# Kernel optimization log

Hardware: AMD Instinct MI355X
Metric: run time of the kernel (lower is better)

## Reference

```python
"""Hybrid bidirectional encoder block (parallel head groups, Hymba-style).

One trunk layer: RMSNorm -> single combined input projection whose columns are
partitioned between two head groups that read the same normalised input:
  * group A (16 heads x 64): RWKV-7 time mixing (data-dependent decay, vector-valued
    in-context-learning-rate state update), one forward and one backward scan with
    separate decay / ICLR parameters, summed; per-head GroupNorm + bonus term.
  * group B (16 heads x 64): 2-D neighbourhood attention over the token grid
    (row = t // GRID_W, col = t % GRID_W), clamped min(8, ROWS) x 16 windows with keys /
    values gathered per query grid row, learned per-head 2-D relative position bias.
Each group output is multiplied by its own SiLU gate path (part of the combined
projection), the groups are concatenated and sent through one output projection,
added to the residual. Then a Gemma-3n style per-layer input embedding p[i] is
projected to D_MODEL, gated by a sigmoid of the (normalised) residual and added.
A final RMSNorm closes the trunk.

Inputs:  x (BATCH, SEQ, D_MODEL) float32, p (DEPTH, BATCH, SEQ, 256) float32, weights.
Output:  (BATCH, SEQ, D_MODEL).
"""
import math
import jax, jax.numpy as jnp
from jax import lax

D_MODEL = 2048
BATCH = 2
SEQ = 16384
DEPTH = 1

GRID_W = 64
PLE_DIM = 256
MIX_W = D_MODEL
RWKV_W = MIX_W // 2
NAT_W = MIX_W - RWKV_W
HEAD_SIZE = 64
RWKV_HEADS = RWKV_W // HEAD_SIZE
NAT_HEADS = NAT_W // HEAD_SIZE
DECAY_LORA = 64
ICLR_LORA = 64
N_DIR = 2
NAT_KH = 8
NAT_KW = 16
NORM_EPS = 1e-6
LNX_EPS = 64e-5
DECAY_SCALE = math.exp(-0.5)

O_R = 0
O_K = RWKV_W
O_V = 2 * RWKV_W
O_WD = 3 * RWKV_W
O_AD = O_WD + N_DIR * DECAY_LORA
SHIFT_W = O_AD + N_DIR * ICLR_LORA
O_G_RWKV = SHIFT_W
O_NAT = SHIFT_W + RWKV_W
IN_W = O_NAT + 4 * NAT_W


def rms_norm(x, g):
    xf = x.astype(jnp.float32)
    y = xf * lax.rsqrt(jnp.mean(xf * xf, axis=-1, keepdims=True) + NORM_EPS)
    return (y * g.astype(jnp.float32)).astype(x.dtype)


def centred_shift_mix(z, mu_prev, mu_next):
    prev = jnp.pad(z[:, :-1], ((0, 0), (1, 0), (0, 0)))
    nxt = jnp.pad(z[:, 1:], ((0, 0), (0, 1), (0, 0)))
    return z + mu_prev * (prev - z) + mu_next * (nxt - z)


def wkv7_scan(r, w, k, v, a_vec, b_vec, reverse):
    """RWKV-7 recurrence, inputs (B, T, H, N) float32, returns (B, T, H, N).
    S_t = S_{t-1} diag(w_t) + (S_{t-1} a_t) b_t^T + v_t k_t^T ;  y_t = S_t r_t
    """
    bsz, _, nh, n = r.shape
    xs = tuple(jnp.moveaxis(t, 1, 0) for t in (r, w, k, v, a_vec, b_vec))

    def step(state, inp):
        r_t, w_t, k_t, v_t, a_t, b_t = inp
        sa = jnp.einsum('bhvk,bhk->bhv', state, a_t)
        state = (state * w_t[:, :, None, :]
                 + sa[..., None] * b_t[:, :, None, :]
                 + v_t[..., None] * k_t[:, :, None, :])
        y = jnp.einsum('bhvk,bhk->bhv', state, r_t)
        return state, y

    s0 = jnp.zeros((bsz, nh, n, n), jnp.float32)
    _, ys = lax.scan(step, s0, xs, reverse=reverse)
    return jnp.moveaxis(ys, 0, 1)


def rwkv7_branch(zs, gate, w0, w2, a0, a2, k_k, k_a, r_k, lnx_w, lnx_b):
    """zs: (B, T, SHIFT_W) token-shifted projections, gate: (B, T, RWKV_W)."""
    bsz, t_len, _ = zs.shape
    zf = zs.astype(jnp.float32)
    hd = (bsz, t_len, RWKV_HEADS, HEAD_SIZE)
    r = zf[..., O_R:O_K]
    k = zf[..., O_K:O_V]
    v = zf[..., O_V:O_WD]
    wd = zf[..., O_WD:O_AD].reshape(bsz, t_len, N_DIR, DECAY_LORA)
    ad = zf[..., O_AD:SHIFT_W].reshape(bsz, t_len, N_DIR, ICLR_LORA)
    f32 = lambda a: a.astype(jnp.float32)
    decay = jnp.exp(-DECAY_SCALE * jax.nn.sigmoid(
        f32(w0) + jnp.einsum('btdr,drc->btdc', jnp.tanh(wd), f32(w2))))
    iclr = jax.nn.sigmoid(f32(a0) + jnp.einsum('btdr,drc->btdc', ad, f32(a2)))
    kk = (k * f32(k_k)).reshape(hd)
    kk = kk / jnp.maximum(jnp.sqrt(jnp.sum(kk * kk, axis=-1, keepdims=True)), 1e-12)
    k_dir = k[:, :, None, :] * (1.0 + (iclr - 1.0) * f32(k_a))
    rh, vh = r.reshape(hd), v.reshape(hd)
    ys = []
    for d in range(N_DIR):
        ys.append(wkv7_scan(rh, decay[:, :, d].reshape(hd), k_dir[:, :, d].reshape(hd), vh,
                            -kk, kk * iclr[:, :, d].reshape(hd), reverse=(d == 1)))
    y = ys[0] + ys[1]
    mu = jnp.mean(y, axis=-1, keepdims=True)
    var = jnp.mean(jnp.square(y - mu), axis=-1, keepdims=True)
    y = (y - mu) * lax.rsqrt(var + LNX_EPS)
    y = y * f32(lnx_w).reshape(RWKV_HEADS, HEAD_SIZE) + f32(lnx_b).reshape(RWKV_HEADS, HEAD_SIZE)
    bonus = jnp.sum(rh * k.reshape(hd) * f32(r_k), axis=-1, keepdims=True) * vh
    out = (y + bonus).reshape(bsz, t_len, RWKV_W) * jax.nn.silu(gate.astype(jnp.float32))
    return out.astype(zs.dtype)


def nat2d_branch(q, k, v, rpb):
    """2-D neighbourhood attention. q, k, v: (B, T, NAT_W); rpb: (H, 2*NAT_KH-1, 2*NAT_KW-1)."""
    bsz, t_len, _ = q.shape
    rows = t_len // GRID_W
    kh = min(NAT_KH, rows)
    scale = HEAD_SIZE ** -0.5

    def to_grid(a):
        return a.reshape(bsz, rows, GRID_W, NAT_HEADS, HEAD_SIZE).transpose(0, 3, 1, 2, 4)

    qg, kg, vg = to_grid(q), to_grid(k), to_grid(v)
    row_start = jnp.clip(jnp.arange(rows) - kh // 2, 0, rows - kh)
    cols = jnp.arange(GRID_W)
    col_idx = jnp.clip(cols - NAT_KW // 2, 0, GRID_W - NAT_KW)[:, None] + jnp.arange(NAT_KW)[None, :]
    bias_c = col_idx - cols[:, None] + (NAT_KW - 1)

    def one_row(args):
        r, q_row = args
        rs = row_start[r]
        k_rows = lax.dynamic_slice_in_dim(kg, rs, kh, axis=2)
        v_rows = lax.dynamic_slice_in_dim(vg, rs, kh, axis=2)
        k_nb = k_rows[:, :, :, col_idx]
        v_nb = v_rows[:, :, :, col_idx]
        s = jnp.einsum('bhcd,bhicjd->bhcij', q_row, k_nb).astype(jnp.float32) * scale
        bias_r = rs + jnp.arange(kh) - r + (NAT_KH - 1)
        bias = rpb[:, bias_r[None, :, None], bias_c[:, None, :]]
        s = s + bias.astype(jnp.float32)[None]
        prob = jax.nn.softmax(s.reshape(bsz, NAT_HEADS, GRID_W, kh * NAT_KW), axis=-1)
        prob = prob.reshape(bsz, NAT_HEADS, GRID_W, kh, NAT_KW).astype(q.dtype)
        return jnp.einsum('bhcij,bhicjd->bhcd', prob, v_nb)

    out = lax.map(one_row, (jnp.arange(rows), jnp.moveaxis(qg, 2, 0)))
    return out.transpose(1, 0, 3, 2, 4).reshape(bsz, t_len, NAT_W)


def setup_inputs(seed: int = 0) -> dict:
    key = jax.random.key(seed)
    ks = jax.random.split(key, 24)
    nrm = lambda k, s: jax.random.normal(k, s, jnp.float32)
    return {
        "x": nrm(ks[0], (BATCH, SEQ, D_MODEL)),
        "p": nrm(ks[1], (DEPTH, BATCH, SEQ, PLE_DIM)),
        "norm_mix_g": 1.0 + 0.02 * nrm(ks[2], (DEPTH, D_MODEL)),
        "w_in": nrm(ks[3], (DEPTH, D_MODEL, IN_W)) * D_MODEL ** -0.5,
        "shift_mu_prev": jax.random.uniform(ks[4], (DEPTH, SHIFT_W), jnp.float32, 0.0, 0.5),
        "shift_mu_next": jax.random.uniform(ks[5], (DEPTH, SHIFT_W), jnp.float32, 0.0, 0.5),
        "decay_w0": jax.random.uniform(ks[6], (DEPTH, N_DIR, RWKV_W), jnp.float32, -6.0, 1.0),
        "decay_w2": nrm(ks[7], (DEPTH, N_DIR, DECAY_LORA, RWKV_W)) * 0.5 * DECAY_LORA ** -0.5,
        "iclr_a0": 0.5 * nrm(ks[8], (DEPTH, N_DIR, RWKV_W)),
        "iclr_a2": nrm(ks[9], (DEPTH, N_DIR, ICLR_LORA, RWKV_W)) * 0.5 * ICLR_LORA ** -0.5,
        "k_k": 0.85 + 0.05 * nrm(ks[10], (DEPTH, RWKV_W)),
        "k_a": 1.0 + 0.05 * nrm(ks[11], (DEPTH, RWKV_W)),
        "r_k": 0.1 * nrm(ks[12], (DEPTH, RWKV_HEADS, HEAD_SIZE)),
        "lnx_w": 1.0 + 0.02 * nrm(ks[13], (DEPTH, RWKV_W)),
        "lnx_b": 0.02 * nrm(ks[14], (DEPTH, RWKV_W)),
        "nat_rpb": 0.1 * nrm(ks[15], (DEPTH, NAT_HEADS, 2 * NAT_KH - 1, 2 * NAT_KW - 1)),
        "w_out": nrm(ks[16], (DEPTH, MIX_W, D_MODEL)) * MIX_W ** -0.5,
        "ple_norm_g": 1.0 + 0.02 * nrm(ks[17], (DEPTH, D_MODEL)),
        "w_ple_gate": nrm(ks[18], (DEPTH, D_MODEL, D_MODEL)) * D_MODEL ** -0.5,
        "w_ple_proj": nrm(ks[19], (DEPTH, PLE_DIM, D_MODEL)) * PLE_DIM ** -0.5,
        "final_norm_g": 1.0 + 0.02 * nrm(ks[20], (D_MODEL,)),
    }


def reference(x, p, norm_mix_g, w_in, shift_mu_prev, shift_mu_next, decay_w0, decay_w2,
              iclr_a0, iclr_a2, k_k, k_a, r_k, lnx_w, lnx_b, nat_rpb, w_out,
              ple_norm_g, w_ple_gate, w_ple_proj, final_norm_g):
    h = x
    for i in range(DEPTH):
        hn = rms_norm(h, norm_mix_g[i])
        z = hn @ w_in[i]
        zs = centred_shift_mix(z[..., :SHIFT_W], shift_mu_prev[i], shift_mu_next[i])
        y_a = rwkv7_branch(zs, z[..., O_G_RWKV:O_NAT], decay_w0[i], decay_w2[i],
                           iclr_a0[i], iclr_a2[i], k_k[i], k_a[i], r_k[i], lnx_w[i], lnx_b[i])
        qn = z[..., O_NAT:O_NAT + NAT_W]
        kn = z[..., O_NAT + NAT_W:O_NAT + 2 * NAT_W]
        vn = z[..., O_NAT + 2 * NAT_W:O_NAT + 3 * NAT_W]
        gn = z[..., O_NAT + 3 * NAT_W:O_NAT + 4 * NAT_W]
        y_b = nat2d_branch(qn, kn, vn, nat_rpb[i]) * jax.nn.silu(gn)
        h = h + jnp.concatenate([y_a, y_b], axis=-1) @ w_out[i]
        ple_gate = jax.nn.sigmoid(rms_norm(h, ple_norm_g[i]) @ w_ple_gate[i])
        h = h + (p[i] @ w_ple_proj[i]) * ple_gate
    return rms_norm(h, final_norm_g)
```

## Files before the change

### kernel.hip

```cpp
#include <hip/hip_runtime.h>
#include <hip/hip_cooperative_groups.h>
#include <cstdio>
namespace cg = cooperative_groups;

#ifndef MULTI_LAUNCH
#define MULTI_LAUNCH 0
#endif

#define LAS __attribute__((address_space(3)))
typedef unsigned short u16;
typedef short bf16x8 __attribute__((ext_vector_type(8)));
typedef float f32x4 __attribute__((ext_vector_type(4)));
typedef float f32x2 __attribute__((ext_vector_type(2)));
typedef unsigned u32x4 __attribute__((ext_vector_type(4)));
typedef unsigned u32x2 __attribute__((ext_vector_type(2)));
typedef const __attribute__((address_space(4))) f32x2* cf2p;

constexpr int SEQ = 16384, NTOK = 32768, DM = 2048, RW = 1024;
constexpr int NC = 64, LC = SEQ / NC;
constexpr int NTHREADS = 512, LDS_XB = 131072, LDS_BYTES = 131072 + 16;
constexpr float DECAY_SCALE = 0.6065306597126334f;

constexpr size_t MiB = 1ull << 20;
constexpr size_t O_W1T = 0, O_W2T = 33 * MiB, O_W3T = 41 * MiB, O_WPT = 49 * MiB, O_WLT = 50 * MiB;
// ... 179 lines not shown
    }
};
struct EpiBf {
    static constexpr bool PERM = true;
    u16* O; int ld;
    __device__ __forceinline__ void operator()(const AccT& acc, const Unit& u, int wr, int wc, int fr, int fq) const {
        const int row0 = u.pm * 256 + wr * 64 + fr, col0 = u.pn * 256 + wc * 32 + 8 * fq;
#pragma unroll
        for (int ai = 0; ai < 2; ++ai)
#pragma unroll
            for (int m = 0; m < 4; ++m) { u16* rowp = O + (size_t)(row0 + ai * 128 + m * 16) * ld + col0;
#pragma unroll
                for (int bj = 0; bj < 2; ++bj) { const f32x4 v0 = acc[ai][bj][m][0], v1 = acc[ai][bj][m][1];
                    u32x4 w; w.x = cvt_pk_bf16(v0[0], v0[1]); w.y = cvt_pk_bf16(v0[2], v0[3]); w.z = cvt_pk_bf16(v1[0], v1[1]); w.w = cvt_pk_bf16(v1[2], v1[3]);
                    *(u32x4*)(rowp + bj * 128) = w; } }
    }
};
struct EpiLora {
    static constexpr bool PERM = false;
    const float *w0, *a0; float *Wd, *IC;
    __device__ __forceinline__ void operator()(const AccT& acc, const Unit& u, int wr, int wc, int fr, int fq) const {
        const int row0 = u.pm * 256 + wr * 64 + fr, col0 = u.pn * 256 + wc * 32 + 4 * fq;
        if (u.pn < 4) {
#pragma unroll
            for (int bj = 0; bj < 2; ++bj)
#pragma unroll
                for (int n = 0; n < 2; ++n) { const int col = col0 + bj * 128 + n * 16; const f32x4 wv = *(const f32x4*)(w0 + col);
#pragma unroll
                    for (int ai = 0; ai < 2; ++ai)
#pragma unroll
                        for (int m = 0; m < 4; ++m) { const int row = row0 + ai * 128 + m * 16; f32x4 o;
#pragma unroll
                            for (int j = 0; j < 4; ++j) o[j] = __expf(-DECAY_SCALE * sigmoidf_(wv[j] + acc[ai][bj][m][n][j]));
                            *(f32x4*)(Wd + (size_t)row * RW + col) = o; asm volatile("" ::: "memory"); } }
        } else {
#pragma unroll
            for (int bj = 0; bj < 2; ++bj)
#pragma unroll
                for (int n = 0; n < 2; ++n) { const int col = col0 - 1024 + bj * 128 + n * 16; const f32x4 av0 = *(const f32x4*)(a0 + col);
#pragma unroll
                    for (int ai = 0; ai < 2; ++ai)
#pragma unroll
                        for (int m = 0; m < 4; ++m) { const int row = row0 + ai * 128 + m * 16; f32x4 o;
#pragma unroll
                            for (int j = 0; j < 4; ++j) o[j] = sigmoidf_(av0[j] + acc[ai][bj][m][n][j]);
                            *(f32x4*)(IC + (size_t)row * RW + col) = o; asm volatile("" ::: "memory"); } }
        }
    }
};
struct EpiH {
    static constexpr bool PERM = false;
    const float* X; float* H;
    __device__ __forceinline__ void operator()(const AccT& acc, const Unit& u, int wr, int wc, int fr, int fq) const {
        const int row0 = u.pm * 256 + wr * 64 + fr, col0 = u.pn * 256 + wc * 32 + 4 * fq;
#pragma unroll
        for (int ai = 0; ai < 2; ++ai)
#pragma unroll
            for (int m = 0; m < 4; ++m) { const size_t ro = (size_t)(row0 + ai * 128 + m * 16) * DM + col0;
#pragma unroll
                for (int bj = 0; bj < 2; ++bj)
#pragma unroll
                    for (int n = 0; n < 2; ++n) { const size_t o = ro + bj * 128 + n * 16; *(f32x4*)(H + o) = acc[ai][bj][m][n] + *(const f32x4*)(X + o); } asm volatile("" ::: "memory"); }
    }
};
struct EpiGate {
    static constexpr bool PERM = false;
    float* H; const u16* PP;
    __device__ __forceinline__ void operator()(const AccT& acc, const Unit& u, int wr, int wc, int fr, int fq) const {
        const int row0 = u.pm * 256 + wr * 64 + fr, col0 = u.pn * 256 + wc * 32 + 4 * fq;
#pragma unroll
        for (int ai = 0; ai < 2; ++ai)
#pragma unroll
            for (int m = 0; m < 4; ++m) { const size_t ro = (size_t)(row0 + ai * 128 + m * 16) * DM + col0;
#pragma unroll
                for (int bj = 0; bj < 2; ++bj)
#pragma unroll
                    for (int n = 0; n < 2; ++n) { const size_t o = ro + bj * 128 + n * 16; const f32x4 h = *(const f32x4*)(H + o); const u32x2 pw = *(const u32x2*)(PP + o);
                        const f32x4 a = acc[ai][bj][m][n]; f32x4 r;
                        r[0] = h[0] + bflo(pw.x) * sigmoidf_(a[0]); r[1] = h[1] + bfhi(pw.x) * sigmoidf_(a[1]); r[2] = h[2] + bflo(pw.y) * sigmoidf_(a[2]); r[3] = h[3] + bfhi(pw.y) * sigmoidf_(a[3]);
                        *(f32x4*)(H + o) = r; asm volatile("" ::: "memory"); } }
    }
};

template <class Epi> __device__ __forceinline__ void run_gemm(unsigned char* lds, const u16* A, const u16* Bt, int M, int N, int K, const Epi& E) {
    pg8::Gemm g; g.A = A; g.Bt = Bt; g.M = M; g.N = N; g.K = K;
    pg8::StaticOrder S; S.init(M, N, gridDim.x, blockIdx.x);
    pg8::gemm_phase<Epi>((LAS unsigned char*)lds, g, S, E);
    __syncthreads();
}

__device__ __forceinline__ void transpose_cvt(const float* __restrict__ src, int K, int N, u16* __restrict__ dst, int ldd, float* tile) {
    const int tid = threadIdx.x, tn = N / 64, ntile = (K / 64) * tn;
    for (int t = blockIdx.x; t < ntile; t += gridDim.x) {
        const int k0 = (t / tn) * 64, n0 = (t % tn) * 64;
#pragma unroll
        for (int ps = 0; ps < 2; ++ps) { const int r = (tid >> 4) + ps * 32, c4 = (tid & 15) * 4; const f32x4 v = *(const f32x4*)(src + (size_t)(k0 + r) * N + n0 + c4);
            tile[r * 65 + c4] = v[0]; tile[r * 65 + c4 + 1] = v[1]; tile[r * 65 + c4 + 2] = v[2]; tile[r * 65 + c4 + 3] = v[3]; }
        __syncthreads();
        { const int n = tid >> 3, ks = (tid & 7) * 8; u32x4 w;
          w.x = cvt_pk_bf16(tile[(ks + 0) * 65 + n], tile[(ks + 1) * 65 + n]); w.y = cvt_pk_bf16(tile[(ks + 2) * 65 + n], tile[(ks + 3) * 65 + n]);
          w.z = cvt_pk_bf16(tile[(ks + 4) * 65 + n], tile[(ks + 5) * 65 + n]); w.w = cvt_pk_bf16(tile[(ks + 6) * 65 + n], tile[(ks + 7) * 65 + n]);
          *(u32x4*)(dst + (size_t)(n0 + n) * ldd + k0 + ks) = w; }
        __syncthreads();
    }
}
__device__ __forceinline__ void build_wlt(const Params& p) {
    u16* W = (u16*)(p.ws + O_WLT);
    for (int i = blockIdx.x * NTHREADS + threadIdx.x; i < 2 * 2048 * 256; i += gridDim.x * NTHREADS) {
        const int k = i & 255, n = (i >> 8) & 2047, d = i >> 19; float v = 0.f;
        if (n < 1024) { if ((k >> 6) == d) v = p.decay_w2[((size_t)d * 64 + (k & 63)) * RW + n]; }
        else { if ((k >> 6) == 2 + d) v = p.iclr_a2[((size_t)d * 64 + (k & 63)) * RW + (n - 1024)]; }
        W[i] = (u16)(cvt_pk_bf16(v, 0.f) & 0xffffu);
    }
}
template <bool BF> __device__ __forceinline__ void rownorm(const float* src, const float* __restrict__ g, void* dst) {
    const int lane = threadIdx.x & 63, wid = threadIdx.x >> 6;
    for (int row = blockIdx.x * 8 + wid; row < NTOK; row += gridDim.x * 8) {
        const float* s = src + (size_t)row * DM + lane * 4; f32x4 v[8]; float ss = 0.f;
#pragma unroll
        for (int i = 0; i < 8; ++i) { v[i] = *(const f32x4*)(s + i * 256); ss += v[i][0] * v[i][0] + v[i][1] * v[i][1] + v[i][2] * v[i][2] + v[i][3] * v[i][3]; }
#pragma unroll
        for (int o = 32; o >= 1; o >>= 1) ss += __shfl_xor(ss, o);
        const float sc = rsqrtf(ss * (1.0f / DM) + 1e-6f);
#pragma unroll
        for (int i = 0; i < 8; ++i) { const f32x4 gv = *(const f32x4*)(g + lane * 4 + i * 256); const f32x4 o = v[i] * sc * gv;
            if (BF) { u32x2 w; w.x = cvt_pk_bf16(o[0], o[1]); w.y = cvt_pk_bf16(o[2], o[3]); *(u32x2*)((u16*)dst + (size_t)row * DM + lane * 4 + i * 256) = w; }
            else *(f32x4*)((float*)dst + (size_t)row * DM + lane * 4 + i * 256) = o; }
    }
}

__device__ __forceinline__ void ld16bf(const u16* p, float* o) {
    const u32x4 a = *(const u32x4*)p, b = *(const u32x4*)(p + 8);
    o[0] = bflo(a.x); o[1] = bfhi(a.x); o[2] = bflo(a.y); o[3] = bfhi(a.y); o[4] = bflo(a.z); o[5] = bfhi(a.z); o[6] = bflo(a.w); o[7] = bfhi(a.w);
    o[8] = bflo(b.x); o[9] = bfhi(b.x); o[10] = bflo(b.y); o[11] = bfhi(b.y); o[12] = bflo(b.z); o[13] = bfhi(b.z); o[14] = bflo(b.w); o[15] = bfhi(b.w);
}
__device__ __forceinline__ void st16bf(u16* p, const float* v) {
    u32x4 a, b; a.x = cvt_pk_bf16(v[0], v[1]); a.y = cvt_pk_bf16(v[2], v[3]); a.z = cvt_pk_bf16(v[4], v[5]); a.w = cvt_pk_bf16(v[6], v[7]);
    b.x = cvt_pk_bf16(v[8], v[9]); b.y = cvt_pk_bf16(v[10], v[11]); b.z = cvt_pk_bf16(v[12], v[13]); b.w = cvt_pk_bf16(v[14], v[15]);
    *(u32x4*)p = a; *(u32x4*)(p + 8) = b;
}
__device__ __forceinline__ void shift16(const u16* zc, bool hp, bool hn, const float* __restrict__ mp, const float* __restrict__ mn, int c, float* o) {
    float z[16], zp[16], zn[16]; ld16bf(zc + c, z);
    if (hp) ld16bf(zc - 3328 + c, zp); else {
#pragma unroll
        for (int j = 0; j < 16; ++j) zp[j] = 0.f; }
    if (hn) ld16bf(zc + 3328 + c, zn); else {
#pragma unroll
        for (int j = 0; j < 16; ++j) zn[j] = 0.f; }
#pragma unroll
    for (int j4 = 0; j4 < 4; ++j4) { const f32x4 a = *(const f32x4*)(mp + c + j4 * 4), b = *(const f32x4*)(mn + c + j4 * 4);
#pragma unroll
        for (int j = 0; j < 4; ++j) { const int q = j4 * 4 + j; o[q] = z[q] + a[j] * (zp[q] - z[q]) + b[j] * (zn[q] - z[q]); } }
}
__device__ __forceinline__ void prep_phase(const Params& p) {
    const int lane = threadIdx.x & 63, wid = threadIdx.x >> 6;
    const u16* ZS = (const u16*)(p.ws + O_ZS);
    float* R = (float*)(p.ws + O_R); float* A = (float*)(p.ws + O_A); u16* V = (u16*)(p.ws + O_V); u16* Kb = (u16*)(p.ws + O_K); u16* AL = (u16*)(p.ws + O_AL); float* BON = (float*)(p.ws + O_BON);
    for (int t = blockIdx.x * 8 + wid; t < NTOK; t += gridDim.x * 8) {
        const int tt = t & (SEQ - 1); const bool hp = tt > 0, hn = tt < SEQ - 1;
        const u16* zc = ZS + (size_t)t * 3328; const int c = lane * 16;
        float r[16], k[16], v[16];
        shift16(zc, hp, hn, p.mu_prev, p.mu_next, c, r);
        shift16(zc, hp, hn, p.mu_prev, p.mu_next, 1024 + c, k);
        shift16(zc, hp, hn, p.mu_prev, p.mu_next, 2048 + c, v);
        float kk[16], s2 = 0.f, bs = 0.f;
#pragma unroll
        for (int j4 = 0; j4 < 4; ++j4) { const f32x4 kkv = *(const f32x4*)(p.k_k + c + j4 * 4), rkv = *(const f32x4*)(p.r_k + c + j4 * 4);
#pragma unroll
            for (int j = 0; j < 4; ++j) { const int q = j4 * 4 + j; kk[q] = k[q] * kkv[j]; s2 += kk[q] * kk[q]; bs += r[q] * k[q] * rkv[j]; } }
        s2 += __shfl_xor(s2, 1); s2 += __shfl_xor(s2, 2); bs += __shfl_xor(bs, 1); bs += __shfl_xor(bs, 2);
        const float inv = -1.0f / fmaxf(sqrtf(s2), 1e-12f);
        const size_t o = (size_t)t * RW + c;
#pragma unroll
        for (int j4 = 0; j4 < 4; ++j4) { *(f32x4*)(R + o + j4 * 4) = (f32x4){r[j4 * 4], r[j4 * 4 + 1], r[j4 * 4 + 2], r[j4 * 4 + 3]};
            *(f32x4*)(A + o + j4 * 4) = (f32x4){kk[j4 * 4] * inv, kk[j4 * 4 + 1] * inv, kk[j4 * 4 + 2] * inv, kk[j4 * 4 + 3] * inv}; }
        st16bf(Kb + o, k); st16bf(V + o, v);
        if ((lane & 3) == 0) BON[(size_t)t * 16 + (lane >> 2)] = bs;
        { const int cl = 3072 + lane * 4; const u32x2 zw = *(const u32x2*)(zc + cl); u32x2 pw = {0u, 0u}, nw = {0u, 0u};
          if (hp) pw = *(const u32x2*)(zc - 3328 + cl); if (hn) nw = *(const u32x2*)(zc + 3328 + cl);
          const f32x4 a = *(const f32x4*)(p.mu_prev + cl), b = *(const f32x4*)(p.mu_next + cl);
          const float z4[4] = {bflo(zw.x), bfhi(zw.x), bflo(zw.y), bfhi(zw.y)}, p4[4] = {bflo(pw.x), bfhi(pw.x), bflo(pw.y), bfhi(pw.y)}, n4[4] = {bflo(nw.x), bfhi(nw.x), bflo(nw.y), bfhi(nw.y)};
          float o4[4];
#pragma unroll
          for (int j = 0; j < 4; ++j) { float s = z4[j] + a[j] * (p4[j] - z4[j]) + b[j] * (n4[j] - z4[j]); o4[j] = (lane < 32) ? tanhf(s) : s; }
          u32x2 w; w.x = cvt_pk_bf16(o4[0], o4[1]); w.y = cvt_pk_bf16(o4[2], o4[3]); *(u32x2*)(AL + (size_t)t * 256 + lane * 4) = w; }
    }
}

__device__ __forceinline__ void nat_phase(const Params& p, float* ldsf) {
    const int lane = threadIdx.x & 63, wid = __builtin_amdgcn_readfirstlane(threadIdx.x >> 6), l15 = lane & 15, lq = lane >> 4;
    const u16* Qn = (const u16*)p.out; const u16* Kn = Qn + (size_t)NTOK * RW; const u16* VT = Kn + (size_t)NTOK * RW; const u16* Gn = VT + (size_t)NTOK * RW;
    u16* MIX = (u16*)(p.ws + O_HN);
    for (int item = blockIdx.x * 8 + wid; item < 8192; item += gridDim.x * 8) {
        const int r = item & 255, h = (item >> 8) & 15, b = item >> 12;
        const int rs = min(max(r - 4, 0), 248);
        const u16* Qb = Qn + (size_t)(b * SEQ + r * 64) * RW + h * 64;
        const u16* Kb = Kn + (size_t)(b * SEQ + rs * 64) * RW + h * 64;
        const u16* Vb = VT + (size_t)((b * 16 + h) * 64) * SEQ + rs * 64;
        float* tb = ldsf + wid * 256;
        { const float* rpb = p.rpb + h * 465 + (rs - r + 7) * 31;
#pragma unroll
          for (int q = 0; q < 4; ++q) { const int e = lane + q * 64; if (e < 248) tb[e] = rpb[e]; } }
#pragma unroll 1
        for (int qt = 0; qt < 4; ++qt) {
            const int c0 = qt * 16, cs0 = (qt == 0) ? 0 : (qt == 1 ? 8 : (qt == 2 ? 24 : 32));
            const int c = c0 + l15, csq = min(max(c - 8, 0), 48);
            const bf16x8 bq0 = *(const bf16x8*)(Qb + (size_t)c * RW + lq * 8), bq1 = *(const bf16x8*)(Qb + (size_t)c * RW + 32 + lq * 8);
            f32x4 sc[8][2];
#pragma unroll
            for (int i = 0; i < 8; ++i)
#pragma unroll
                for (int hf = 0; hf < 2; ++hf) { const u16* kp = Kb + (size_t)(i * 64 + cs0 + (l15 >> 2) * 8 + hf * 4 + (l15 & 3)) * RW + lq * 8;
                    const bf16x8 a0 = *(const bf16x8*)kp, a1 = *(const bf16x8*)(kp + 32); f32x4 z = {0.f, 0.f, 0.f, 0.f};
                    z = __builtin_amdgcn_mfma_f32_16x16x32_bf16(a0, bq0, z, 0, 0, 0); z = __builtin_amdgcn_mfma_f32_16x16x32_bf16(a1, bq1, z, 0, 0, 0); sc[i][hf] = z; }
            float mx = -1e30f;
#pragma unroll
            for (int i = 0; i < 8; ++i)
#pragma unroll
                for (int hf = 0; hf < 2; ++hf)
#pragma unroll
                    for (int j = 0; j < 4; ++j) { const int kc = cs0 + lq * 8 + hf * 4 + j; const bool valid = (kc >= csq) && (kc < csq + 16); const int bc = valid ? (kc - c + 15) : 0;
                        const float s = valid ? sc[i][hf][j] * 0.125f + tb[i * 31 + bc] : -1e30f; sc[i][hf][j] = s; mx = fmaxf(mx, s); }
            mx = fmaxf(mx, __shfl_xor(mx, 16)); mx = fmaxf(mx, __shfl_xor(mx, 32));
            float sum = 0.f;
#pragma unroll
            for (int i = 0; i < 8; ++i)
#pragma unroll
                for (int hf = 0; hf < 2; ++hf)
#pragma unroll
                    for (int j = 0; j < 4; ++j) { const float e = __expf(sc[i][hf][j] - mx); sc[i][hf][j] = e; sum += e; }
            sum += __shfl_xor(sum, 16); sum += __shfl_xor(sum, 32);
            const float inv = 1.0f / sum;
            f32x4 o[4];
#pragma unroll
            for (int mt = 0; mt < 4; ++mt) o[mt] = (f32x4){0.f, 0.f, 0.f, 0.f};
#pragma unroll
            for (int i = 0; i < 8; ++i) {
                u32x4 pw; pw.x = cvt_pk_bf16(sc[i][0][0] * inv, sc[i][0][1] * inv); pw.y = cvt_pk_bf16(sc[i][0][2] * inv, sc[i][0][3] * inv);
                pw.z = cvt_pk_bf16(sc[i][1][0] * inv, sc[i][1][1] * inv); pw.w = cvt_pk_bf16(sc[i][1][2] * inv, sc[i][1][3] * inv);
                const bf16x8 bp = __builtin_bit_cast(bf16x8, pw);
#pragma unroll
                for (int mt = 0; mt < 4; ++mt) { const u16* vp = Vb + (size_t)(mt * 16 + l15) * SEQ + i * 64 + cs0 + lq * 8;
                    o[mt] = __builtin_amdgcn_mfma_f32_16x16x32_bf16(*(const bf16x8*)vp, bp, o[mt], 0, 0, 0); }
            }
            const size_t tok = (size_t)(b * SEQ + r * 64 + c);
#pragma unroll
            for (int mt = 0; mt < 4; ++mt) { const int ch = h * 64 + mt * 16 + lq * 4; const u32x2 gw = *(const u32x2*)(Gn + tok * RW + ch);
                const float g0 = bflo(gw.x), g1 = bfhi(gw.x), g2 = bflo(gw.y), g3 = bfhi(gw.y);
                u32x2 w; w.x = cvt_pk_bf16(o[mt][0] * g0 * sigmoidf_(g0), o[mt][1] * g1 * sigmoidf_(g1)); w.y = cvt_pk_bf16(o[mt][2] * g2 * sigmoidf_(g2), o[mt][3] * g3 * sigmoidf_(g3));
                *(u32x2*)(MIX + tok * DM + 1024 + ch) = w; }
        }
    }
}

template <int N> __device__ __forceinline__ void fmac_bc(float& d, float bsrc, float o) { asm volatile("v_fmac_f32_dpp %0, %1, %2 row_newbcast:%3 row_mask:0xf bank_mask:0xf" : "+v"(d) : "v"(bsrc), "v"(o), "n"(N)); }
template <int N> __device__ __forceinline__ float mul_bc(float bsrc, float o) { float d; asm volatile("v_mul_f32_dpp %0, %1, %2 row_newbcast:%3 row_mask:0xf bank_mask:0xf" : "=v"(d) : "v"(bsrc), "v"(o), "n"(N)); return d; }
struct In1 { f32x4 w, a, b, kd; unsigned v; u32x2 kw; };
struct In2 { f32x4 w, a, b, kd, r; unsigned v; float yo; u32x2 kw; };
#define DERIVE_B(set) { set.b = -set.a * set.b; asm volatile("" : "+v"(set.b)); }
#define DERIVE_BK(set) { const f32x4 f_ = set.b * ka4 + c04; set.b = -set.a * set.b; const f32x4 k_ = {bflo(set.kw.x), bfhi(set.kw.x), bflo(set.kw.y), bfhi(set.kw.y)}; set.kd = k_ * f_; asm volatile("" : "+v"(set.b), "+v"(set.kd)); }
#define BC(x, k) x[(k) & 3]
template <int K> struct ScanK {
    static constexpr int N0 = K >> 2, N1 = (K + 1) >> 2;
    static __device__ __forceinline__ void dot(const float (&S)[64], const f32x4& a, float& s0, float& s1) {
        fmac_bc<N0>(s0, BC(a, K), S[K]); fmac_bc<N1>(s1, BC(a, K + 1), S[K + 1]);
        if constexpr (K + 2 < 64) ScanK<K + 2>::dot(S, a, s0, s1);
    }
    static __device__ __forceinline__ void upd(float (&S)[64], const In2& in, float sa, float vv, float& y0, float& y1) {
        float t0 = mul_bc<N0>(BC(in.kd, K), vv); float t1 = mul_bc<N1>(BC(in.kd, K + 1), vv);
        fmac_bc<N0>(t0, BC(in.w, K), S[K]); fmac_bc<N1>(t1, BC(in.w, K + 1), S[K + 1]);
        fmac_bc<N0>(t0, BC(in.b, K), sa); fmac_bc<N1>(t1, BC(in.b, K + 1), sa);
        S[K] = t0; S[K + 1] = t1;
        fmac_bc<N0>(y0, BC(in.r, K), t0); fmac_bc<N1>(y1, BC(in.r, K + 1), t1);
        if constexpr (K + 2 < 64) ScanK<K + 2>::upd(S, in, sa, vv, y0, y1);
    }
    static __device__ __forceinline__ void updS(float (&S)[64], const In1& in, float sa, float vv) {
        float t0 = mul_bc<N0>(BC(in.kd, K), vv); float t1 = mul_bc<N1>(BC(in.kd, K + 1), vv);
        fmac_bc<N0>(t0, BC(in.w, K), S[K]); fmac_bc<N1>(t1, BC(in.w, K + 1), S[K + 1]);
        fmac_bc<N0>(t0, BC(in.b, K), sa); fmac_bc<N1>(t1, BC(in.b, K + 1), sa);
        S[K] = t0; S[K + 1] = t1;
        if constexpr (K + 2 < 64) ScanK<K + 2>::updS(S, in, sa, vv);
    }
    static __device__ __forceinline__ void updP(float (&P)[64], const In1& in, float sa) {
        float u0 = mul_bc<N0>(BC(in.w, K), P[K]); float u1 = mul_bc<N1>(BC(in.w, K + 1), P[K + 1]);
        fmac_bc<N0>(u0, BC(in.b, K), sa); fmac_bc<N1>(u1, BC(in.b, K + 1), sa);
        P[K] = u0; P[K + 1] = u1;
        if constexpr (K + 2 < 64) ScanK<K + 2>::updP(P, in, sa);
    }
};
__device__ __forceinline__ void scan_pass1(const Params& p, int d) {
    const int lane = threadIdx.x & 63, wid = __builtin_amdgcn_readfirstlane(threadIdx.x >> 6); const unsigned lo16 = (lane & 15) * 16, lo2 = lane * 2;
    const float* Wd = p.out; const float* Bd = p.out + (size_t)NTOK * RW; const u16* KB = (const u16*)(p.ws + O_K); const float* A = (const float*)(p.ws + O_A);
    const u16* V = (const u16*)(p.ws + O_V); float* PT = (float*)(p.ws + O_PT); float* SLT = (float*)(p.ws + O_SLT); const unsigned lo8 = (lane & 15) * 8;
    constexpr int NS = 32 * (NC - 1);
    for (int item = blockIdx.x * 8 + wid; item < 2 * NS; item += gridDim.x * 8) {
        const bool isP = item >= NS; const int idx = isP ? item - NS : item;
        const int bh = idx / (NC - 1), c = idx - bh * (NC - 1), b = bh >> 4, h = bh & 15;
        const int t0 = d ? (SEQ - 1 - c * LC) : c * LC;
        const size_t off0 = ((size_t)(b * SEQ + t0)) * RW + h * 64; const long stp = d ? -(long)RW : (long)RW;
        const float *wq = Wd + off0, *aq = A + off0, *bq = Bd + off0; const u16* kq = KB + off0; const u16* vq = V + off0;
        const f32x4 ka4 = *(const f32x4*)(p.k_a + h * 64 + (lane & 15) * 4), c04 = 1.0f - ka4;
        float S[64]; int ln = lane; asm volatile("" : "+v"(ln));
#define SB __builtin_amdgcn_sched_barrier(0)
#define LDX(base, o_) (*(const f32x4*)((const char*)((base) + (o_)) + lo16))
        if (!isP) {
#pragma unroll
            for (int i = 0; i < 64; ++i) S[i] = 0.f;
#define LD1(set, s) { const long o_ = (long)min((int)(s), LC - 1) * stp; set.w = LDX(wq, o_); set.a = LDX(aq, o_); set.b = LDX(bq, o_); set.kw = *(const u32x2*)((const char*)(kq + o_) + lo8); set.v = *(const u16*)((const char*)(vq + o_) + lo2); }
#define TOUCH1(set) asm volatile("" :: "v"(set.w), "v"(set.a), "v"(set.b), "v"(set.kw), "v"(set.v))
#define ST1(set) { DERIVE_BK(set); float s0 = 0.f, s1 = 0.f; ScanK<0>::dot(S, set.a, s0, s1); ScanK<0>::updS(S, set, s0 + s1, __uint_as_float(set.v << 16)); }
            In1 i0, i1; LD1(i0, 0);
#pragma unroll 1
            for (int s = 0; s < LC; s += 2) { TOUCH1(i0); SB; LD1(i1, s + 1); SB; ST1(i0); TOUCH1(i1); SB; LD1(i0, s + 2); SB; ST1(i1); }
#undef LD1
#undef TOUCH1
#undef ST1
        } else {
#pragma unroll
            for (int i = 0; i < 64; ++i) S[i] = (ln == i) ? 1.f : 0.f;
#define LD1(set, s) { const long o_ = (long)min((int)(s), LC - 1) * stp; set.w = LDX(wq, o_); set.a = LDX(aq, o_); set.b = LDX(bq, o_); }
#define TOUCH1(set) asm volatile("" :: "v"(set.w), "v"(set.a), "v"(set.b))
#define ST1(set) { DERIVE_B(set); float s0 = 0.f, s1 = 0.f; ScanK<0>::dot(S, set.a, s0, s1); ScanK<0>::updP(S, set, s0 + s1); }
            In1 i0, i1; LD1(i0, 0);
#pragma unroll 1
            for (int s = 0; s < LC; s += 2) { TOUCH1(i0); SB; LD1(i1, s + 1); SB; ST1(i0); TOUCH1(i1); SB; LD1(i0, s + 2); SB; ST1(i1); }
#undef LD1
#undef TOUCH1
#undef ST1
        }
        float* po = (isP ? PT : SLT) + ((size_t)(bh * NC + c)) * 4096 + lane * 64;
#pragma unroll
        for (int i = 0; i < 16; ++i) *(f32x4*)(po + 4 * i) = (f32x4){S[4 * i], S[4 * i + 1], S[4 * i + 2], S[4 * i + 3]};
    }
}
template <int J> struct CombJ {
    static __device__ __forceinline__ void run(const LAS float* pl, float srow, float (&acc)[4]) {
        const f32x4 q = *(const LAS f32x4*)(pl + J * 64);
        fmac_bc<J>(acc[0], srow, q[0]); fmac_bc<J>(acc[1], srow, q[1]); fmac_bc<J>(acc[2], srow, q[2]); fmac_bc<J>(acc[3], srow, q[3]);
// ... 24 lines not shown
            const f32x4 acc = (f32x4){ac[0], ac[1], ac[2], ac[3]} + SLV; \
            if (lq == 0) { *(LAS f32x4*)(rowb + k4 * 4) = acc; *(f32x4*)(si + (size_t)((c) + 1) * 4096) = acc; } \
            srow = rowb[lane]; \
            { LAS float* pn = pbuf + (((c) + 1) & 1) * 4096 + tid * 8; *(LAS f32x4*)pn = PA; *(LAS f32x4*)(pn + 4) = PB; } \
            PLD(PA, PB, (c) + 4); SLD(SLV, (c) + 3); \
            __syncthreads(); }
#pragma unroll 1
        for (int c = 0; c < NC - 1; c += 3) { CSTEP(c, pa0, pb0, sl0); CSTEP(c + 1, pa1, pb1, sl1); CSTEP(c + 2, pa2, pb2, sl2); }
#undef CSTEP
#undef PLD
#undef SLD
    }
}
__device__ __forceinline__ void scan_pass2(const Params& p, int d) {
    const int lane = threadIdx.x & 63, wid = __builtin_amdgcn_readfirstlane(threadIdx.x >> 6); const unsigned lo16 = (lane & 15) * 16, lo2 = lane * 2, lo4b = lane * 4;
    const float* Wd = p.out; const float* Bd = p.out + (size_t)NTOK * RW; const u16* KB = (const u16*)(p.ws + O_K); const float* A = (const float*)(p.ws + O_A); const float* R = (const float*)(p.ws + O_R); const unsigned lo8 = (lane & 15) * 8;
    const u16* V = (const u16*)(p.ws + O_V); const float* SIT = (const float*)(p.ws + O_SIT); float* Y = (float*)(p.ws + O_Y);
    for (int item = blockIdx.x * 8 + wid; item < 32 * NC; item += gridDim.x * 8) {
        const int bh = item / NC, c = item - bh * NC, b = bh >> 4, h = bh & 15;
        const int t0 = d ? (SEQ - 1 - c * LC) : c * LC;
        const size_t off0 = ((size_t)(b * SEQ + t0)) * RW + h * 64; const long stp = d ? -(long)RW : (long)RW;
        const float *wq = Wd + off0, *aq = A + off0, *bq = Bd + off0, *rq = R + off0; const u16* kq = KB + off0; const u16* vq = V + off0; float* yq = Y + off0;
        const f32x4 ka4 = *(const f32x4*)(p.k_a + h * 64 + (lane & 15) * 4), c04 = 1.0f - ka4;
        float S[64];
        if (c == 0) {
#pragma unroll
            for (int i = 0; i < 64; ++i) S[i] = 0.f;
        } else { const float* si = SIT + ((size_t)(bh * NC + c)) * 4096 + lane * 64;
#pragma unroll
            for (int i = 0; i < 16; ++i) { const f32x4 q = *(const f32x4*)(si + 4 * i); S[4 * i] = q[0]; S[4 * i + 1] = q[1]; S[4 * i + 2] = q[2]; S[4 * i + 3] = q[3]; } }
#define LD2(set, s) { const long o_ = (long)min((int)(s), LC - 1) * stp; set.w = LDX(wq, o_); set.a = LDX(aq, o_); set.b = LDX(bq, o_); set.kw = *(const u32x2*)((const char*)(kq + o_) + lo8); \
            set.r = LDX(rq, o_); set.v = *(const u16*)((const char*)(vq + o_) + lo2); set.yo = d ? *(const float*)((const char*)(yq + o_) + lo4b) : 0.f; }
#define ST2(set, s) { DERIVE_BK(set); float s0 = 0.f, s1 = 0.f; ScanK<0>::dot(S, set.a, s0, s1); float y0 = set.yo, y1 = 0.f; ScanK<0>::upd(S, set, s0 + s1, __uint_as_float(set.v << 16), y0, y1); *(float*)((char*)(yq + (long)(s) * stp) + lo4b) = y0 + y1; }
#define TOUCH2(set) asm volatile("" :: "v"(set.w), "v"(set.a), "v"(set.b), "v"(set.kw), "v"(set.r), "v"(set.v), "v"(set.yo))
        In2 i0, i1; LD2(i0, 0);
#pragma unroll 1
        for (int s = 0; s < LC; s += 2) { TOUCH2(i0); SB; LD2(i1, s + 1); SB; ST2(i0, s); TOUCH2(i1); SB; LD2(i0, s + 2); SB; ST2(i1, s + 1); }
#undef LD2
#undef ST2
    }
}

__device__ __forceinline__ void post_phase(const Params& p) {
    const int lane = threadIdx.x & 63, wid = threadIdx.x >> 6;
    const float* Y = (const float*)(p.ws + O_Y); const u16* V = (const u16*)(p.ws + O_V); const u16* ZG = (const u16*)(p.ws + O_ZG); const float* BON = (const float*)(p.ws + O_BON);
    u16* MIX = (u16*)(p.ws + O_HN); u16* PB = (u16*)(p.ws + O_AL);
    for (int t = blockIdx.x * 8 + wid; t < NTOK; t += gridDim.x * 8) {
        const int c = lane * 16; const size_t o = (size_t)t * RW + c;
        float y[16], v[16], g[16]; float s = 0.f;
#pragma unroll
        for (int j4 = 0; j4 < 4; ++j4) { const f32x4 a = *(const f32x4*)(Y + o + j4 * 4); y[j4 * 4] = a[0]; y[j4 * 4 + 1] = a[1]; y[j4 * 4 + 2] = a[2]; y[j4 * 4 + 3] = a[3]; s += a[0] + a[1] + a[2] + a[3]; }
        ld16bf(V + o, v); ld16bf(ZG + o, g);
        s += __shfl_xor(s, 1); s += __shfl_xor(s, 2); const float mu = s * (1.0f / 64.0f);
        float q = 0.f;
#pragma unroll
        for (int j = 0; j < 16; ++j) { y[j] -= mu; q += y[j] * y[j]; }
        q += __shfl_xor(q, 1); q += __shfl_xor(q, 2); const float rs = rsqrtf(q * (1.0f / 64.0f) + 64e-5f);
        const float bon = BON[(size_t)t * 16 + (lane >> 2)];
        float outv[16];
#pragma unroll
        for (int j4 = 0; j4 < 4; ++j4) { const f32x4 lw = *(const f32x4*)(p.lnx_w + c + j4 * 4), lb = *(const f32x4*)(p.lnx_b + c + j4 * 4);
#pragma unroll
            for (int j = 0; j < 4; ++j) { const int i = j4 * 4 + j; const float yn = y[i] * rs * lw[j] + lb[j]; outv[i] = (yn + bon * v[i]) * g[i] * sigmoidf_(g[i]); } }
        st16bf(MIX + (size_t)t * DM + c, outv);
        { const f32x4 pv = *(const f32x4*)(p.p + (size_t)t * 256 + lane * 4); u32x2 w; w.x = cvt_pk_bf16(pv[0], pv[1]); w.y = cvt_pk_bf16(pv[2], pv[3]); *(u32x2*)(PB + (size_t)t * 256 + lane * 4) = w; }
    }
}

#define XB_TMO      128
#define XB_XCNT(j)  (256  + 64 * (j))
#define XB_XSUB(j)  (1280 + 64 * (j))
#define XB_XGEN(j)  (2304 + 64 * (j))
#define XB_TOP      3328
#define XB_TOPGEN   3392
#define XCD_BAR_WORDS 3456
#define XB_SPIN_CAP (1u << 18)
__device__ __forceinline__ unsigned xb_ld(unsigned* p)              { return __hip_atomic_load(p, __ATOMIC_RELAXED, __HIP_MEMORY_SCOPE_AGENT); }
__device__ __forceinline__ unsigned xb_add(unsigned* p, unsigned v) { return __hip_atomic_fetch_add(p, v, __ATOMIC_RELAXED, __HIP_MEMORY_SCOPE_AGENT); }
__device__ __forceinline__ unsigned xb_xcc_id() { return (unsigned)__builtin_amdgcn_s_getreg((3 << 11) | 20) & 0xFu; }
#define XB_SPIN(cond, bar) do { unsigned _sp = 0; while (cond) { __builtin_amdgcn_s_sleep(1); \
    if ((++_sp & 255u) == 0u) { if (xb_ld(&(bar)[XB_TMO])) break; if (_sp > XB_SPIN_CAP) { atomicAdd(&(bar)[XB_TMO], 1u); break; } } } } while (0)
struct XcdBarrier { unsigned* bar; unsigned x; volatile LAS unsigned* st; };
__device__ __forceinline__ XcdBarrier xcd_barrier_post(unsigned* bar, volatile LAS unsigned* st) {
    XcdBarrier b; b.bar = bar; b.x = xb_xcc_id(); b.st = st;
    if (threadIdx.x == 0) (void)xb_add(&bar[XB_XCNT(b.x)], 1u);
    return b;
}
__device__ __forceinline__ void xcd_barrier_complete(unsigned* bar, unsigned x, unsigned& nloc, unsigned& nx) {
    const unsigned G = gridDim.x * gridDim.y * gridDim.z;
    unsigned sum, cnt, mine, sp = 0u;
    for (;;) {
        sum = 0u; cnt = 0u; mine = 0u;
#pragma unroll
        for (unsigned j = 0; j < 16; ++j) { const unsigned c = xb_ld(&bar[XB_XCNT(j)]); sum += c; cnt += (c > 0u) ? 1u : 0u; mine = (j == x) ? c : mine; }
        if (sum == G) break;
        __builtin_amdgcn_s_sleep(1);
        if ((++sp & 255u) == 0u) { if (xb_ld(&bar[XB_TMO])) break; if (sp > XB_SPIN_CAP) { atomicAdd(&bar[XB_TMO], 1u); break; } }
    }
    nloc = mine > 0u ? mine : 1u; nx = cnt > 0u ? cnt : 1u;
}
__device__ __forceinline__ void xcd_barrier(const XcdBarrier& b) {
    asm volatile("s_waitcnt vmcnt(0)" ::: "memory");
    __syncthreads();
    if (threadIdx.x == 0) {
        unsigned* bar = b.bar;
        __builtin_amdgcn_s_waitcnt(0);
        unsigned nloc = b.st[0], nx = b.st[1];
        if (nloc == 0u) { xcd_barrier_complete(bar, b.x, nloc, nx); b.st[0] = nloc; b.st[1] = nx; }
        const unsigned old = xb_add(&bar[XB_XSUB(b.x)], 1u);
        const unsigned gen = old / nloc;
        if (old + 1u == (gen + 1u) * nloc) {
            __builtin_amdgcn_fence(__ATOMIC_RELEASE, "agent");
            asm volatile("s_waitcnt vmcnt(0)" ::: "memory");
            const unsigned og = xb_add(&bar[XB_TOP], 1u);
            const unsigned tg = og / nx;
            if (og + 1u == (tg + 1u) * nx) xb_add(&bar[XB_TOPGEN], 1u);
            else XB_SPIN(xb_ld(&bar[XB_TOPGEN]) == tg, bar);
            __builtin_amdgcn_fence(__ATOMIC_ACQUIRE, "agent");
            xb_add(&bar[XB_XGEN(b.x)], 1u);
            asm volatile("s_waitcnt vmcnt(0)" ::: "memory");
        } else {
            XB_SPIN(xb_ld(&bar[XB_XGEN(b.x)]) == gen, bar);
            __builtin_amdgcn_fence(__ATOMIC_ACQUIRE, "agent");
            asm volatile("s_waitcnt vmcnt(0)" ::: "memory");
        }
    }
    __syncthreads();
}

__global__ void __launch_bounds__(NTHREADS, 2) mega(Params p) {
    extern __shared__ __attribute__((aligned(16))) unsigned char lds[];
    cg::grid_group grid = cg::this_grid();
    unsigned char* ws = p.ws;
    volatile LAS unsigned* xbw = (volatile LAS unsigned*)((LAS unsigned char*)lds + LDS_XB);
    if (threadIdx.x < 4) xbw[threadIdx.x] = 0u;
    __syncthreads();
    const XcdBarrier xbar = xcd_barrier_post((unsigned*)(ws + O_BAR), xbw);
#define PH_ON(n) (p.ph_lo <= (n) && (n) < p.ph_hi)
#define PH_END(n) do { if ((n) + 1 < p.ph_hi) { if ((n) == 0) grid.sync(); else xcd_barrier(xbar); } } while (0)
#ifndef PROBE_PH
#define PROBE_PH -1
#endif
#define RUN(n, ...) if (PH_ON(n)) { __VA_ARGS__ if (PROBE_PH == (n)) { __syncthreads(); __VA_ARGS__ } PH_END(n); }
    RUN(0,
        transpose_cvt(p.w_in, 2048, 8448, (u16*)(ws + O_W1T), 2048, (float*)lds);
        transpose_cvt(p.w_out, 2048, 2048, (u16*)(ws + O_W2T), 2048, (float*)lds);
        transpose_cvt(p.w_ple_gate, 2048, 2048, (u16*)(ws + O_W3T), 2048, (float*)lds);
        transpose_cvt(p.w_ple_proj, 256, 2048, (u16*)(ws + O_WPT), 256, (float*)lds);
        build_wlt(p);
        rownorm<true>(p.x, p.norm_mix_g, ws + O_HN);)
    RUN(1, {
        EpiZ e; e.zs = (u16*)(ws + O_ZS); e.zg = (u16*)(ws + O_ZG); e.qn = (u16*)p.out; e.kn = e.qn + (size_t)NTOK * RW; e.vt = e.kn + (size_t)NTOK * RW; e.gn = e.vt + (size_t)NTOK * RW;
        run_gemm(lds, (const u16*)(ws + O_HN), (const u16*)(ws + O_W1T), NTOK, 8448, 2048, e); })
    RUN(2, if (threadIdx.x < 256) { nat_phase(p, (float*)lds); prep_phase(p); } else { prep_phase(p); nat_phase(p, (float*)lds); })
#define SCAN_DIR(d, pb) \
    RUN(pb, { \
        EpiLora e; e.w0 = p.decay_w0 + (d) * RW; e.a0 = p.iclr_a0 + (d) * RW; e.Wd = p.out; e.IC = p.out + (size_t)NTOK * RW; \
        run_gemm(lds, (const u16*)(ws + O_AL), (const u16*)(ws + O_WLT) + (size_t)(d) * 2048 * 256, NTOK, 2048, 256, e); }) \
    RUN(pb + 1, scan_pass1(p, d);) \
    RUN(pb + 2, scan_combine(p, lds);) \
    RUN(pb + 3, scan_pass2(p, d);)
    SCAN_DIR(0, 3)
    SCAN_DIR(1, 7)
    RUN(11, post_phase(p);)
    RUN(12, {
        EpiH e; e.X = p.x; e.H = p.out;
        run_gemm(lds, (const u16*)(ws + O_HN), (const u16*)(ws + O_W2T), NTOK, 2048, 2048, e);
        EpiBf e2; e2.O = (u16*)(ws + O_R); e2.ld = DM;
        run_gemm(lds, (const u16*)(ws + O_AL), (const u16*)(ws + O_WPT), NTOK, 2048, 256, e2); })
    RUN(13, rownorm<true>(p.out, p.ple_norm_g, ws + O_HN);)
    RUN(14, {
        EpiGate e; e.H = p.out; e.PP = (const u16*)(ws + O_R);
        run_gemm(lds, (const u16*)(ws + O_HN), (const u16*)(ws + O_W3T), NTOK, 2048, 2048, e); })
    RUN(15, rownorm<false>(p.out, p.final_g, p.out);)
}

extern "C" void kernel_launch(void* const* d_in, const int* in_sizes, int n_in, void* d_out, int out_size, void* d_ws, size_t ws_size, hipStream_t stream) {
    static int grid = 0;
    if (grid == 0) {
        if (n_in != 21 || out_size != NTOK * DM || ws_size < WS_END) { fprintf(stderr, "kernel_launch: unexpected shapes (n_in %d out %d ws %zu need %zu)\n", n_in, out_size, ws_size, (size_t)WS_END); grid = -1; return; }
        int dev = 0, cus = 0, per_cu = 0;
        hipGetDevice(&dev); hipDeviceGetAttribute(&cus, hipDeviceAttributeMultiprocessorCount, dev);
        hipFuncSetAttribute((const void*)mega, hipFuncAttributeMaxDynamicSharedMemorySize, LDS_BYTES);
        hipOccupancyMaxActiveBlocksPerMultiprocessor(&per_cu, (const void*)mega, NTHREADS, LDS_BYTES);
        if (per_cu < 1) { fprintf(stderr, "kernel_launch: occupancy query says %d blocks/CU\n", per_cu); grid = -1; return; }
        grid = cus;
    }
    if (grid < 0) return;
    Params p{};
    const float** f = (const float**)&p;
    for (int i = 0; i < 21; ++i) f[i] = (const float*)d_in[i];
    p.out = (float*)d_out; p.ws = (unsigned char*)d_ws;
    hipMemsetAsync((unsigned char*)d_ws + O_BAR, 0, XCD_BAR_WORDS * sizeof(unsigned), stream);
#if MULTI_LAUNCH
    for (int ph = 0; ph < 16; ++ph) { p.ph_lo = ph; p.ph_hi = ph + 1; hipLaunchKernelGGL(mega, dim3(grid), dim3(NTHREADS), LDS_BYTES, stream, p); }
#else
    p.ph_lo = 0; p.ph_hi = 16;
    void* args[] = {&p};
    hipError_t e = hipLaunchCooperativeKernel((const void*)mega, dim3(grid), dim3(NTHREADS), args, LDS_BYTES, stream);
    if (e != hipSuccess) fprintf(stderr, "cooperative launch failed: %s (grid %d)\n", hipGetErrorString(e), grid);
#endif
}
```

Measured before the change: 5.180 ms.

## Process prep phase in 16-token strips with sliding-window shift reuse

```diff
diff --git a/kernel.hip b/kernel.hip
--- a/kernel.hip
+++ b/kernel.hip
@@ -355,38 +355,87 @@
 #pragma unroll
         for (int j = 0; j < 4; ++j) { const int q = j4 * 4 + j; o[q] = z[q] + a[j] * (zp[q] - z[q]) + b[j] * (zn[q] - z[q]); } }
 }
+struct Z16 { u32x4 a, b; };
+__device__ __forceinline__ Z16 ldz(const u16* p) { Z16 z; z.a = *(const u32x4*)p; z.b = *(const u32x4*)(p + 8); return z; }
+__device__ __forceinline__ Z16 zz() { Z16 z; z.a = (u32x4){0u, 0u, 0u, 0u}; z.b = z.a; return z; }
+__device__ __forceinline__ void unz(const Z16& z, float* o) {
+    o[0] = bflo(z.a.x); o[1] = bfhi(z.a.x); o[2] = bflo(z.a.y); o[3] = bfhi(z.a.y); o[4] = bflo(z.a.z); o[5] = bfhi(z.a.z); o[6] = bflo(z.a.w); o[7] = bfhi(z.a.w);
+    o[8] = bflo(z.b.x); o[9] = bfhi(z.b.x); o[10] = bflo(z.b.y); o[11] = bfhi(z.b.y); o[12] = bflo(z.b.z); o[13] = bfhi(z.b.z); o[14] = bflo(z.b.w); o[15] = bfhi(z.b.w);
+}
+__device__ __forceinline__ void ld16f(const float* p, float* o) {
+#pragma unroll
+    for (int j = 0; j < 4; ++j) { const f32x4 v = *(const f32x4*)(p + 4 * j); o[4 * j] = v[0]; o[4 * j + 1] = v[1]; o[4 * j + 2] = v[2]; o[4 * j + 3] = v[3]; }
+}
+__device__ __forceinline__ void mix16(const Z16& zp, const Z16& zc, const Z16& zn, const float* mp, const float* mn, float* o) {
+    float p_[16], c_[16], n_[16]; unz(zp, p_); unz(zc, c_); unz(zn, n_);
+#pragma unroll
+    for (int q = 0; q < 16; ++q) o[q] = c_[q] + mp[q] * (p_[q] - c_[q]) + mn[q] * (n_[q] - c_[q]);
+}
 __device__ __forceinline__ void prep_phase(const Params& p) {
-    const int lane = threadIdx.x & 63, wid = threadIdx.x >> 6;
+    const int lane = threadIdx.x & 63, wid = threadIdx.x >> 6, c = lane * 16;
     const u16* ZS = (const u16*)(p.ws + O_ZS);
     float* R = (float*)(p.ws + O_R); float* A = (float*)(p.ws + O_A); u16* V = (u16*)(p.ws + O_V); u16* Kb = (u16*)(p.ws + O_K); u16* AL = (u16*)(p.ws + O_AL); float* BON = (float*)(p.ws + O_BON);
-    for (int t = blockIdx.x * 8 + wid; t < NTOK; t += gridDim.x * 8) {
-        const int tt = t & (SEQ - 1); const bool hp = tt > 0, hn = tt < SEQ - 1;
-        const u16* zc = ZS + (size_t)t * 3328; const int c = lane * 16;
-        float r[16], k[16], v[16];
-        shift16(zc, hp, hn, p.mu_prev, p.mu_next, c, r);
-        shift16(zc, hp, hn, p.mu_prev, p.mu_next, 1024 + c, k);
-        shift16(zc, hp, hn, p.mu_prev, p.mu_next, 2048 + c, v);
-        float kk[16], s2 = 0.f, bs = 0.f;
-#pragma unroll
-        for (int j4 = 0; j4 < 4; ++j4) { const f32x4 kkv = *(const f32x4*)(p.k_k + c + j4 * 4), rkv = *(const f32x4*)(p.r_k + c + j4 * 4);
-#pragma unroll
-            for (int j = 0; j < 4; ++j) { const int q = j4 * 4 + j; kk[q] = k[q] * kkv[j]; s2 += kk[q] * kk[q]; bs += r[q] * k[q] * rkv[j]; } }
-        s2 += __shfl_xor(s2, 1); s2 += __shfl_xor(s2, 2); bs += __shfl_xor(bs, 1); bs += __shfl_xor(bs, 2);
-        const float inv = -1.0f / fmaxf(sqrtf(s2), 1e-12f);
-        const size_t o = (size_t)t * RW + c;
-#pragma unroll
-        for (int j4 = 0; j4 < 4; ++j4) { *(f32x4*)(R + o + j4 * 4) = (f32x4){r[j4 * 4], r[j4 * 4 + 1], r[j4 * 4 + 2], r[j4 * 4 + 3]};
-            *(f32x4*)(A + o + j4 * 4) = (f32x4){kk[j4 * 4] * inv, kk[j4 * 4 + 1] * inv, kk[j4 * 4 + 2] * inv, kk[j4 * 4 + 3] * inv}; }
-        st16bf(Kb + o, k); st16bf(V + o, v);
-        if ((lane & 3) == 0) BON[(size_t)t * 16 + (lane >> 2)] = bs;
-        { const int cl = 3072 + lane * 4; const u32x2 zw = *(const u32x2*)(zc + cl); u32x2 pw = {0u, 0u}, nw = {0u, 0u};
-          if (hp) pw = *(const u32x2*)(zc - 3328 + cl); if (hn) nw = *(const u32x2*)(zc + 3328 + cl);
-          const f32x4 a = *(const f32x4*)(p.mu_prev + cl), b = *(const f32x4*)(p.mu_next + cl);
-          const float z4[4] = {bflo(zw.x), bfhi(zw.x), bflo(zw.y), bfhi(zw.y)}, p4[4] = {bflo(pw.x), bfhi(pw.x), bflo(pw.y), bfhi(pw.y)}, n4[4] = {bflo(nw.x), bfhi(nw.x), bflo(nw.y), bfhi(nw.y)};
-          float o4[4];
-#pragma unroll
-          for (int j = 0; j < 4; ++j) { float s = z4[j] + a[j] * (p4[j] - z4[j]) + b[j] * (n4[j] - z4[j]); o4[j] = (lane < 32) ? tanhf(s) : s; }
-          u32x2 w; w.x = cvt_pk_bf16(o4[0], o4[1]); w.y = cvt_pk_bf16(o4[2], o4[3]); *(u32x2*)(AL + (size_t)t * 256 + lane * 4) = w; }
+    for (int t0 = (blockIdx.x * 8 + wid) * 16; t0 < NTOK; t0 += gridDim.x * 8 * 16) {
+        const int tt0 = t0 & (SEQ - 1);
+        {
+            float mpk[16], mnk[16], kkc[16]; ld16f(p.mu_prev + 1024 + c, mpk); ld16f(p.mu_next + 1024 + c, mnk); ld16f(p.k_k + c, kkc);
+            const u16* zc = ZS + (size_t)t0 * 3328 + 1024 + c;
+            Z16 kp = tt0 > 0 ? ldz(zc - 3328) : zz(), kc = ldz(zc);
+#pragma unroll 2
+            for (int i = 0; i < 16; ++i) {
+                const bool hn = (tt0 + i) < SEQ - 1; const Z16 kn = hn ? ldz(zc + (size_t)(i + 1) * 3328) : zz();
+                float k[16], kk[16]; mix16(kp, kc, kn, mpk, mnk, k);
+                float s2 = 0.f;
+#pragma unroll
+                for (int q = 0; q < 16; ++q) { kk[q] = k[q] * kkc[q]; s2 += kk[q] * kk[q]; }
+                s2 += __shfl_xor(s2, 1); s2 += __shfl_xor(s2, 2);
+                const float inv = -1.0f / fmaxf(sqrtf(s2), 1e-12f);
+                const size_t o = (size_t)(t0 + i) * RW + c;
+#pragma unroll
+                for (int j4 = 0; j4 < 4; ++j4) *(f32x4*)(A + o + j4 * 4) = (f32x4){kk[j4 * 4] * inv, kk[j4 * 4 + 1] * inv, kk[j4 * 4 + 2] * inv, kk[j4 * 4 + 3] * inv};
+                st16bf(Kb + o, k);
+                kp = kc; kc = kn;
+            }
+        }
+        {
+            float mpr[16], mnr[16], rkc[16]; ld16f(p.mu_prev + c, mpr); ld16f(p.mu_next + c, mnr); ld16f(p.r_k + c, rkc);
+            const u16* zc = ZS + (size_t)t0 * 3328 + c;
+            Z16 rp = tt0 > 0 ? ldz(zc - 3328) : zz(), rc = ldz(zc);
+#pragma unroll 2
+            for (int i = 0; i < 16; ++i) {
+                const bool hn = (tt0 + i) < SEQ - 1; const Z16 rn = hn ? ldz(zc + (size_t)(i + 1) * 3328) : zz();
+                const size_t o = (size_t)(t0 + i) * RW + c;
+                float r[16], k[16]; mix16(rp, rc, rn, mpr, mnr, r); unz(ldz(Kb + o), k);
+                float bs = 0.f;
+#pragma unroll
+                for (int q = 0; q < 16; ++q) bs += r[q] * k[q] * rkc[q];
+                bs += __shfl_xor(bs, 1); bs += __shfl_xor(bs, 2);
+#pragma unroll
+                for (int j4 = 0; j4 < 4; ++j4) *(f32x4*)(R + o + j4 * 4) = (f32x4){r[j4 * 4], r[j4 * 4 + 1], r[j4 * 4 + 2], r[j4 * 4 + 3]};
+                if ((lane & 3) == 0) BON[(size_t)(t0 + i) * 16 + (lane >> 2)] = bs;
+                rp = rc; rc = rn;
+            }
+        }
+        {
+            float mpv[16], mnv[16]; ld16f(p.mu_prev + 2048 + c, mpv); ld16f(p.mu_next + 2048 + c, mnv);
+            const int cl = 3072 + lane * 4; const f32x4 la = *(const f32x4*)(p.mu_prev + cl), lb = *(const f32x4*)(p.mu_next + cl);
+            const u16* zc = ZS + (size_t)t0 * 3328;
+            Z16 vp = tt0 > 0 ? ldz(zc - 3328 + 2048 + c) : zz(), vc = ldz(zc + 2048 + c);
+            u32x2 lp = tt0 > 0 ? *(const u32x2*)(zc - 3328 + cl) : (u32x2){0u, 0u}, lc = *(const u32x2*)(zc + cl);
+#pragma unroll 2
+            for (int i = 0; i < 16; ++i) {
+                const bool hn = (tt0 + i) < SEQ - 1; const u16* zn = zc + (size_t)(i + 1) * 3328;
+                const Z16 vn = hn ? ldz(zn + 2048 + c) : zz(); const u32x2 ln = hn ? *(const u32x2*)(zn + cl) : (u32x2){0u, 0u};
+                float v[16]; mix16(vp, vc, vn, mpv, mnv, v);
+                st16bf(V + (size_t)(t0 + i) * RW + c, v);
+                const float z4[4] = {bflo(lc.x), bfhi(lc.x), bflo(lc.y), bfhi(lc.y)}, p4[4] = {bflo(lp.x), bfhi(lp.x), bflo(lp.y), bfhi(lp.y)}, n4[4] = {bflo(ln.x), bfhi(ln.x), bflo(ln.y), bfhi(ln.y)};
+                float o4[4];
+#pragma unroll
+                for (int j = 0; j < 4; ++j) { const float sft = z4[j] + la[j] * (p4[j] - z4[j]) + lb[j] * (n4[j] - z4[j]); o4[j] = (lane < 32) ? tanhf(sft) : sft; }
+                u32x2 w; w.x = cvt_pk_bf16(o4[0], o4[1]); w.y = cvt_pk_bf16(o4[2], o4[3]); *(u32x2*)(AL + (size_t)(t0 + i) * 256 + lane * 4) = w;
+                vp = vc; vc = vn; lp = lc; lc = ln;
+            }
+        }
     }
 }
 
@@ -717,7 +766,7 @@
     RUN(1, {
         EpiZ e; e.zs = (u16*)(ws + O_ZS); e.zg = (u16*)(ws + O_ZG); e.qn = (u16*)p.out; e.kn = e.qn + (size_t)NTOK * RW; e.vt = e.kn + (size_t)NTOK * RW; e.gn = e.vt + (size_t)NTOK * RW;
         run_gemm(lds, (const u16*)(ws + O_HN), (const u16*)(ws + O_W1T), NTOK, 8448, 2048, e); })
-    RUN(2, if (threadIdx.x < 256) { nat_phase(p, (float*)lds); prep_phase(p); } else { prep_phase(p); nat_phase(p, (float*)lds); })
+    RUN(2, nat_phase(p, (float*)lds); prep_phase(p);)
 #define SCAN_DIR(d, pb) \
     RUN(pb, { \
         EpiLora e; e.w0 = p.decay_w0 + (d) * RW; e.a0 = p.iclr_a0 + (d) * RW; e.Wd = p.out; e.IC = p.out + (size_t)NTOK * RW; \
```

Result: no change. 5.149 ms (-0.6%).
